# Optimization experiments

Measured on AMD Instinct MI355X. Metric: run time of the kernel, lower is better.

## Reference

```python
"""Hybrid bidirectional encoder layer (parallel gated branches, macaron SwiGLU, sandwich RMSNorm).

Each layer:
  x <- x + 1/2 * postnorm(SwiGLU_1(prenorm(x)))                     (macaron half-step FFN #1)
  u  = prenorm(x);  one combined projection u @ w_in, columns split into
       [conv x | conv B | conv C | q | k | v | mem q | 3 branch gates]
  branch A: short gated conv   y_A = P_A( B * dwconv3_centred( C * x_c ) )
  branch B: GQA self-attention, per-head RMS-normed q/k, 2-D axial rotary (row = t // GRID_W,
            col = t % GRID_W), bidirectional, swept in 128-query blocks; y_B = P_B(attn)
  branch C: 4-head cross-attention into 256 memory tokens;  y_C = P_C(attn)
  merged = sum_b sigmoid(gate_b(u)) * y_b ;  x <- x + postnorm(merged @ w_out)
  x <- x + 1/2 * postnorm(SwiGLU_2(prenorm(x)))                     (macaron half-step FFN #2)

Inputs: x_prompt (BATCH, SEQ, D_MODEL), x_sample (DEC_BATCH, DEC_SEQ, D_MODEL),
        mem_prompt (BATCH, 256, D_MODEL), mem_sample (DEC_BATCH, 256, D_MODEL), weights stacked over DEPTH.
Outputs: (y_prompt (BATCH, SEQ, D_MODEL), y_sample (DEC_BATCH, DEC_SEQ, D_MODEL)).
"""
import jax, jax.numpy as jnp
from jax import lax

D_MODEL = 1024
BATCH = 16
SEQ = 2048
DEPTH = 1
DEC_BATCH = 8
DEC_SEQ = 2048

D_CONV = 512
CONV_W = 3
N_HEADS = 16
N_KV_HEADS = 4
GROUP = N_HEADS // N_KV_HEADS
HEAD_DIM = 64
AXIS_DIM = HEAD_DIM // 2
ROPE_THETA = 10000.0
GRID_W = 64
Q_BLOCK = 128
N_MEM = 256
N_MEM_HEADS = 4
MEM_HEAD_DIM = 128
N_BRANCH = 3
D_FF = 2816
EPS = 1e-6
SPLIT_WIDTHS = (D_CONV, D_CONV, D_CONV, N_HEADS * HEAD_DIM, N_KV_HEADS * HEAD_DIM,
                N_KV_HEADS * HEAD_DIM, N_MEM_HEADS * MEM_HEAD_DIM, N_BRANCH * D_MODEL)
D_IN_PROJ = 3 * D_CONV + (N_HEADS + 2 * N_KV_HEADS) * HEAD_DIM + N_MEM_HEADS * MEM_HEAD_DIM + N_BRANCH * D_MODEL


def rmsnorm(x, g):
    xf = x.astype(jnp.float32)
    y = xf * lax.rsqrt(jnp.mean(xf * xf, axis=-1, keepdims=True) + EPS)
    return (y * g.astype(jnp.float32)).astype(x.dtype)


def swiglu(x, w1, w3, w2):
    return (jax.nn.silu(x @ w1) * (x @ w3)) @ w2


def axial_rope_tables(T):
    rows = T // GRID_W
    row = jnp.repeat(jnp.arange(rows), GRID_W).astype(jnp.float32)
    col = jnp.tile(jnp.arange(GRID_W), rows).astype(jnp.float32)
    inv = 1.0 / (ROPE_THETA ** (jnp.arange(0, AXIS_DIM, 2, dtype=jnp.float32) / AXIS_DIM))
    ang = jnp.concatenate([row[:, None] * inv, col[:, None] * inv], axis=-1)
    return jnp.cos(ang)[:, None, :], jnp.sin(ang)[:, None, :]


def apply_rope(x, cos, sin):
    xf = x.astype(jnp.float32)
    x1, x2 = xf[..., 0::2], xf[..., 1::2]
    out = jnp.stack([x1 * cos - x2 * sin, x1 * sin + x2 * cos], axis=-1)
    return out.reshape(x.shape).astype(x.dtype)


def self_attention(q, k, v):
    B, T = q.shape[0], q.shape[1]
    nblk = T // Q_BLOCK
    qb = q.reshape(B, nblk, Q_BLOCK, N_KV_HEADS, GROUP, HEAD_DIM).transpose(1, 0, 2, 3, 4, 5)
    scale = HEAD_DIM ** -0.5

    def one_block(qblk):
        s = jnp.einsum('bqkgd,bskd->bkgqs', qblk, k).astype(jnp.float32) * scale
        p = jax.nn.softmax(s, axis=-1).astype(v.dtype)
        return jnp.einsum('bkgqs,bskd->bqkgd', p, v)

    o = lax.map(one_block, qb)
    return o.transpose(1, 0, 2, 3, 4, 5).reshape(B, T, N_HEADS * HEAD_DIM)


def memory_attention(qm, mem, mem_norm, w_mem_kv):
    B, T = qm.shape[0], qm.shape[1]
    M = mem.shape[1]
    kv = rmsnorm(mem, mem_norm) @ w_mem_kv
    km, vm = jnp.split(kv, 2, axis=-1)
    km = km.reshape(B, M, N_MEM_HEADS, MEM_HEAD_DIM)
    vm = vm.reshape(B, M, N_MEM_HEADS, MEM_HEAD_DIM)
    qh = qm.reshape(B, T, N_MEM_HEADS, MEM_HEAD_DIM)
    s = jnp.einsum('bqhd,bmhd->bhqm', qh, km).astype(jnp.float32) * (MEM_HEAD_DIM ** -0.5)
    p = jax.nn.softmax(s, axis=-1).astype(vm.dtype)
    return jnp.einsum('bhqm,bmhd->bqhd', p, vm).reshape(B, T, N_MEM_HEADS * MEM_HEAD_DIM)


def encoder_layer(x, mem, p):
    B, T, _ = x.shape
    h = rmsnorm(x, p['ffn1_pre'])
    x = x + 0.5 * rmsnorm(swiglu(h, p['ffn1_w1'], p['ffn1_w3'], p['ffn1_w2']), p['ffn1_post'])

    u = rmsnorm(x, p['mix_pre'])
    proj = u @ p['w_in']
    offs, acc = [], 0
    for w in SPLIT_WIDTHS[:-1]:
        acc += w
        offs.append(acc)
    cx, cb, cc, q, k, v, qm, g = jnp.split(proj, offs, axis=-1)

    z = cc * cx
    zp = jnp.pad(z, ((0, 0), (1, 1), (0, 0)))
    cw = p['conv_w']
    zc = zp[:, :-2] * cw[0] + zp[:, 1:-1] * cw[1] + zp[:, 2:] * cw[2] + p['conv_b']
    y_conv = (cb * zc) @ p['p_conv']

    q = rmsnorm(q.reshape(B, T, N_HEADS, HEAD_DIM), p['q_norm'])
    k = rmsnorm(k.reshape(B, T, N_KV_HEADS, HEAD_DIM), p['k_norm'])
    v = v.reshape(B, T, N_KV_HEADS, HEAD_DIM)
    cos, sin = axial_rope_tables(T)
    q = apply_rope(q, cos, sin)
    k = apply_rope(k, cos, sin)
    y_attn = self_attention(q, k, v) @ p['p_attn']

    y_mem = memory_attention(qm, mem, p['mem_norm'], p['w_mem_kv']) @ p['p_mem']

    gates = jax.nn.sigmoid(g + p['b_gate']).reshape(B, T, N_BRANCH, D_MODEL)
    merged = gates[:, :, 0] * y_conv + gates[:, :, 1] * y_attn + gates[:, :, 2] * y_mem
    x = x + rmsnorm(merged @ p['w_out'], p['mix_post'])

    h = rmsnorm(x, p['ffn2_pre'])
    x = x + 0.5 * rmsnorm(swiglu(h, p['ffn2_w1'], p['ffn2_w3'], p['ffn2_w2']), p['ffn2_post'])
    return x


def setup_inputs(seed: int = 0) -> dict:
    key = jax.random.key(seed)
    ks = iter(jax.random.split(key, 40))

    def nrm(shape, scale):
        return jax.random.normal(next(ks), shape, jnp.float32) * scale

    def gain(n):
        return 1.0 + nrm((DEPTH, n), 0.02)

    L, D = DEPTH, D_MODEL
    return {
        'x_prompt': nrm((BATCH, SEQ, D), 1.0),
        'x_sample': nrm((DEC_BATCH, DEC_SEQ, D), 1.0),
        'mem_prompt': nrm((BATCH, N_MEM, D), 1.0),
        'mem_sample': nrm((DEC_BATCH, N_MEM, D), 1.0),
        'ffn1_pre': gain(D),
        'ffn1_w1': nrm((L, D, D_FF), D ** -0.5),
        'ffn1_w3': nrm((L, D, D_FF), D ** -0.5),
        'ffn1_w2': nrm((L, D_FF, D), D_FF ** -0.5),
        'ffn1_post': gain(D),
        'mix_pre': gain(D),
        'w_in': nrm((L, D, D_IN_PROJ), D ** -0.5),
        'conv_w': nrm((L, CONV_W, D_CONV), CONV_W ** -0.5),
        'conv_b': nrm((L, D_CONV), 0.02),
        'p_conv': nrm((L, D_CONV, D), D_CONV ** -0.5),
        'q_norm': gain(HEAD_DIM),
        'k_norm': gain(HEAD_DIM),
        'p_attn': nrm((L, N_HEADS * HEAD_DIM, D), (N_HEADS * HEAD_DIM) ** -0.5),
        'mem_norm': gain(D),
        'w_mem_kv': nrm((L, D, 2 * N_MEM_HEADS * MEM_HEAD_DIM), D ** -0.5),
        'p_mem': nrm((L, N_MEM_HEADS * MEM_HEAD_DIM, D), (N_MEM_HEADS * MEM_HEAD_DIM) ** -0.5),
        'b_gate': nrm((L, N_BRANCH * D), 0.02),
        'w_out': nrm((L, D, D), D ** -0.5),
        'mix_post': gain(D),
        'ffn2_pre': gain(D),
        'ffn2_w1': nrm((L, D, D_FF), D ** -0.5),
        'ffn2_w3': nrm((L, D, D_FF), D ** -0.5),
        'ffn2_w2': nrm((L, D_FF, D), D_FF ** -0.5),
        'ffn2_post': gain(D),
    }


def reference(x_prompt, x_sample, mem_prompt, mem_sample,
              ffn1_pre, ffn1_w1, ffn1_w3, ffn1_w2, ffn1_post,
              mix_pre, w_in, conv_w, conv_b, p_conv, q_norm, k_norm, p_attn,
              mem_norm, w_mem_kv, p_mem, b_gate, w_out, mix_post,
              ffn2_pre, ffn2_w1, ffn2_w3, ffn2_w2, ffn2_post):
    params = {
        'ffn1_pre': ffn1_pre, 'ffn1_w1': ffn1_w1, 'ffn1_w3': ffn1_w3, 'ffn1_w2': ffn1_w2,
        'ffn1_post': ffn1_post, 'mix_pre': mix_pre, 'w_in': w_in, 'conv_w': conv_w,
        'conv_b': conv_b, 'p_conv': p_conv, 'q_norm': q_norm, 'k_norm': k_norm,
        'p_attn': p_attn, 'mem_norm': mem_norm, 'w_mem_kv': w_mem_kv, 'p_mem': p_mem,
        'b_gate': b_gate, 'w_out': w_out, 'mix_post': mix_post, 'ffn2_pre': ffn2_pre,
        'ffn2_w1': ffn2_w1, 'ffn2_w3': ffn2_w3, 'ffn2_w2': ffn2_w2, 'ffn2_post': ffn2_post,
    }
    y_prompt = x_prompt
    y_sample = x_sample
    for l in range(DEPTH):
        p = {name: arr[l] for name, arr in params.items()}
        y_prompt = encoder_layer(y_prompt, mem_prompt, p)
        y_sample = encoder_layer(y_sample, mem_sample, p)
    return (y_prompt, y_sample)
```

## Files before the change

### kernel.hip

```cpp
#include <hip/hip_runtime.h>
#include <hip/hip_cooperative_groups.h>
#include <cstdio>
#include <cstdint>
namespace pg8 {
#define PG8_LAS __attribute__((address_space(3)))
typedef unsigned short bf16_t;
typedef short bf16x8 __attribute__((ext_vector_type(8)));
typedef float f32x4 __attribute__((ext_vector_type(4)));
typedef unsigned u32x4 __attribute__((ext_vector_type(4)));
constexpr int BM = 256, BK = 64, HALF = 128, HTB = HALF * BK * 2  , STAGE_BYTES = 8 * HTB, NXCD = 8, WGM = 8;

__host__ __device__ __forceinline__ int lds_byte(int r, int c) { const int st = (r >> 4) * 2 + (c >> 5), rr = r & 15, cc = c & 31, ob = rr * 64 + cc * 2; return st * 1024 + (ob ^ (((ob >> 9) & 1) << 5)); }
__host__ __device__ __forceinline__ void stage_rc(int b, int& R, int& C) { const int st = b / 1024, sb = b % 1024, swz = sb ^ (((sb >> 9) & 1) << 5); R = (st >> 1) * 16 + swz / 64; C = (st & 1) * 32 + (swz % 64) / 2; }
__host__ __device__ __forceinline__ int perm32(int rho) { const int n = rho >> 4, i = rho & 15; return 8 * (i >> 2) + 4 * n + (i & 3); }

struct Unit { int pm, pn; };
struct Gemm { const bf16_t* A; const bf16_t* Bt; int M, N, K, lda; };

struct StaticOrder {
    int nM, nN, nwg, G, c;
    __host__ __device__ void init(int M, int N, int G_, int c_) { nM = M / BM; nN = N / BM; nwg = nM * nN; G = G_; c = c_; }
    __host__ __device__ bool next(int i, Unit& u) const {
        const long L = (long)i * G + c; if (L >= nwg) return false;
        int wgid = (int)L; { const int q = nwg / NXCD, r = nwg % NXCD, xcd = wgid % NXCD, off = wgid / NXCD; wgid = (xcd < r ? xcd * (q + 1) : r * (q + 1) + (xcd - r) * q) + off; }
// ... 285 lines not shown
  const bf16*ksrc=Kh+(long)lane*DM+wid*8;
  const bf16*vsrc=Vh+(long)(16*(wid&3)+(lane>>2))*DM+(wid>>2)*32+(lane&3)*8;
  const unsigned kdst=lds0+LDS_K+wid*1024, vdst=lds0+LDS_V+wid*1024;
  #define DMA_K(t,slot) glds16(ksrc+(long)(t)*KVBLK*DM,(unsigned)__builtin_amdgcn_readfirstlane(kdst+(slot)))
  #define DMA_V(t,slot) glds16(vsrc+(long)(t)*KVBLK*DM,(unsigned)__builtin_amdgcn_readfirstlane(vdst+(slot)))
  const int vb0=(int)(lds0+LDS_V)+((lane>>4)&1)*32+(lane&3)*8+(4*hi+((lane&15)>>2))*64;
  const char*Kbase=shm+LDS_K; bf16x8 kf[8];
  const lds_cptr shm3=(lds_cptr)shm; const lds_cptr kp0=shm3+LDS_K+hi*1024+r32*16; const lds_cptr vp0=shm3+LDS_V+((lane>>4)&1)*32+(lane&3)*8+(4*hi+((lane&15)>>2))*64;
  DMA_K(0,0);DMA_V(0,0);DMA_K(1,SLOTB);
  bf16x8 qr[4];
  #pragma unroll
  for(int d0=0;d0<4;++d0)qr[d0]=*reinterpret_cast<const bf16x8*>(&Qw[(long)r32*DM+d0*16+hi*8]);
  float mhat=0.f,l_reg=0.f;f32x16 o[2];o[0]=f32x16{};o[1]=f32x16{};f32x16 negm=f32x16{};asm volatile("":"+v"(negm));
  const int qrel=wid*QBLK+r32;
  #define CMASK(P0,P1,t) do{}while(0)
  bool resc=false;
  #define START(P0,P1) do{ const float rm=rowmax(P0,P1); resc=false; \
    { const float dl=rm; mhat=fadd_s(mhat,dl); \
      _Pragma("unroll") for(int r=0;r<16;++r){P0[r]=fsub_s(P0[r],dl);P1[r]=fsub_s(P1[r],dl);} \
      _Pragma("unroll") for(int r=0;r<16;++r)negm[r]=-mhat; asm volatile("":"+v"(negm)); } \
    _Pragma("unroll") for(int r=0;r<16;++r)P0[r]=__builtin_amdgcn_exp2f(P0[r]); }while(0)
  #define RESC() do{ if(resc){ asm volatile("s_waitcnt lgkmcnt(0)":::"memory"); \
      _Pragma("unroll") for(int d_=0;d_<2;++d_) _Pragma("unroll") for(int r=0;r<16;++r)o[d_][r]*=wsf[crow(r,hi)]; } }while(0)
  f32x16 pA0,pA1,pB0,pB1;
  int sl_prev=0,sl_cur=0,sl_next=SLOTB;
  #define ROT() do{sl_prev=sl_cur;sl_cur=sl_next;sl_next=(sl_next==(NSLOT-1)*SLOTB)?0:sl_next+SLOTB;}while(0)
  DMA_K(2,2*SLOTB);
  WAIT_BAR(3);
  qkt(pA0,pA1,Kbase,qr,negm,r32,hi);asm volatile("s_nop 15\n\ts_nop 7":"+v"(pA0),"+v"(pA1));CMASK(pA0,pA1,0);
  START(pA0,pA1);
  _Pragma("unroll") for(int r=0;r<16;++r)pA1[r]=__builtin_amdgcn_exp2f(pA1[r]);
  WAIT_BAR(0);
  DMA_K(3,0);DMA_V(1,SLOTB);
  ROT();
  kload8(kf,kp0+sl_cur);
  WAIT_BAR(2);
  s16x4 vlo[8],vhi[8]; u32x4 pw0,pw1,pw2,pw3;
  #define PKW(P,B) cvtpk_s(P[B],P[B+1])
  #define PAF(k) __builtin_bit_cast(bf16x8,pw##k)
  #define VFR(i) (bf16x8){vlo[i][0],vlo[i][1],vlo[i][2],vlo[i][3],vhi[i][0],vhi[i][1],vhi[i][2],vhi[i][3]}
  #define PIN(x) asm volatile("":"+v"(x))
  #define MX3(a,b,c) __builtin_fmaxf(__builtin_fmaxf((a),(b)),(c))
  #define GAPA(MF,A0,A1,A2,A3,W0,W1,PW) do{ MF; sacc+=A0; sacc+=A1; sacc+=A2; sacc+=A3; PIN(sacc); W0; W1; PIN(PW); SBAR(); }while(0)
  #define EX(v) __builtin_amdgcn_exp2f(v)
  #define GAPB(MF,X,B) do{ MF; X[B]=EX(X[B]); X[B+1]=EX(X[B+1]); X[B+2]=EX(X[B+2]); X[B+3]=EX(X[B+3]); PIN(X); SBAR(); }while(0)
  #define VRD(i) do{ vlo[i]=vtr(vp_+(((i)>>2)*4096+((i)&3)*1024)); vhi[i]=vtr(vp_+(((i)>>2)*4096+((i)&3)*1024+512)); }while(0)
  #define KRD(G,j) do{ if(G){ kload2(kf,kp0+sl_next,j); SBAR(); } }while(0)
  #define STEP(C0,C1,P0,P1,t,GK,GV,GL) do{ SBAR(); \
    const lds_cptr vp_=vp0+sl_prev; \
    VRD(0); SBAR(); float sacc=(P0[0]+P0[1]); \
    GAPA(C0=__builtin_amdgcn_mfma_f32_32x32x16_bf16(kf[0],qr[0],negm,0,0,0), P0[2],P0[3],P0[4],P0[5],     pw0[0]=PKW(P0,0), pw0[1]=PKW(P0,2), pw0); \
    VRD(4); SBAR(); GAPA(C1=__builtin_amdgcn_mfma_f32_32x32x16_bf16(kf[1],qr[0],negm,0,0,0), P0[6],P0[7],P0[8],P0[9],     pw0[2]=PKW(P0,4), pw0[3]=PKW(P0,6), pw0); \
    VRD(1); SBAR(); GAPA(C0=__builtin_amdgcn_mfma_f32_32x32x16_bf16(kf[2],qr[1],C0,0,0,0),   P0[10],P0[11],P0[12],P0[13], pw1[0]=PKW(P0,8), pw1[1]=PKW(P0,10), pw1); \
    VRD(5); SBAR(); GAPA(C1=__builtin_amdgcn_mfma_f32_32x32x16_bf16(kf[3],qr[1],C1,0,0,0),   P0[14],P0[15],P1[0],P1[1],   pw1[2]=PKW(P0,12),pw1[3]=PKW(P0,14), pw1); \
    VRD(2); SBAR(); GAPA(C0=__builtin_amdgcn_mfma_f32_32x32x16_bf16(kf[4],qr[2],C0,0,0,0),   P1[2],P1[3],P1[4],P1[5],     pw2[0]=PKW(P1,0), pw2[1]=PKW(P1,2), pw2); \
    VRD(6); SBAR(); GAPA(C1=__builtin_amdgcn_mfma_f32_32x32x16_bf16(kf[5],qr[2],C1,0,0,0),   P1[6],P1[7],P1[8],P1[9],     pw2[2]=PKW(P1,4), pw2[3]=PKW(P1,6), pw2); \
    VRD(3); SBAR(); GAPA(C0=__builtin_amdgcn_mfma_f32_32x32x16_bf16(kf[6],qr[3],C0,0,0,0),   P1[10],P1[11],P1[12],P1[13], pw3[0]=PKW(P1,8), pw3[1]=PKW(P1,10), pw3); \
    VRD(7); SBAR(); GAPA(C1=__builtin_amdgcn_mfma_f32_32x32x16_bf16(kf[7],qr[3],C1,0,0,0),   P1[14],P1[15],0.f,0.f,       pw3[2]=PKW(P1,12),pw3[3]=PKW(P1,14), pw3); \
    l_reg+=sacc; \
    if(GK){DMA_K((t)+3,sl_cur);} if(GV){DMA_V((t)+1,sl_next);} \
    CMASK(C0,C1,t); \
    { float a=MX3(C0[0],C0[1],C1[0]),b=MX3(C0[2],C0[3],C1[1]); a=MX3(a,C1[2],C1[3]); \
      _Pragma("unroll") for(int r=4;r<16;r+=4){a=MX3(a,C0[r],C0[r+1]);b=MX3(b,C0[r+2],C0[r+3]);a=MX3(a,C1[r],C1[r+1]);b=MX3(b,C1[r+2],C1[r+3]);} \
      float rm=__builtin_fmaxf(a,b); { auto rr=__builtin_amdgcn_permlane32_swap(__float_as_uint(rm),__float_as_uint(rm),false,false); rm=__builtin_fmaxf(__uint_as_float(rr[0]),__uint_as_float(rr[1])); } \
      resc=false; \
      if(__builtin_expect(__any(rm>(float)THRL),0)){ const float dl=__builtin_fmaxf(rm,0.f); mhat+=dl; \
        _Pragma("unroll") for(int r=0;r<16;++r){C0[r]-=dl;C1[r]-=dl;} \
        _Pragma("unroll") for(int r=0;r<16;++r)negm[r]=-mhat; asm volatile("":"+v"(negm)); \
        const float f=__builtin_amdgcn_exp2f(-dl); l_reg*=f; if(hi==0)wsf[r32]=f; resc=true; } } \
    SBAR(); \
    GAPB(o[0]=__builtin_amdgcn_mfma_f32_32x32x16_bf16(PAF(0),VFR(0),o[0],0,0,0), C0,0); \
    GAPB(o[1]=__builtin_amdgcn_mfma_f32_32x32x16_bf16(PAF(0),VFR(4),o[1],0,0,0), C0,4); \
    KRD(GL,0); GAPB(o[0]=__builtin_amdgcn_mfma_f32_32x32x16_bf16(PAF(1),VFR(1),o[0],0,0,0), C0,8); \
    KRD(GL,1); GAPB(o[1]=__builtin_amdgcn_mfma_f32_32x32x16_bf16(PAF(1),VFR(5),o[1],0,0,0), C0,12); \
    KRD(GL,2); GAPB(o[0]=__builtin_amdgcn_mfma_f32_32x32x16_bf16(PAF(2),VFR(2),o[0],0,0,0), C1,0); \
    KRD(GL,3); GAPB(o[1]=__builtin_amdgcn_mfma_f32_32x32x16_bf16(PAF(2),VFR(6),o[1],0,0,0), C1,4); \
    GAPB(o[0]=__builtin_amdgcn_mfma_f32_32x32x16_bf16(PAF(3),VFR(3),o[0],0,0,0), C1,8); \
    GAPB(o[1]=__builtin_amdgcn_mfma_f32_32x32x16_bf16(PAF(3),VFR(7),o[1],0,0,0), C1,12); \
    }while(0)
  int t=1;
  #undef CMASK
  #define CMASK(P0,P1,t) do{}while(0)
  for(;t+5<NT;t+=2){
    STEP(pB0,pB1,pA0,pA1,t,true,true,true);     WAIT_BAR(2); RESC(); ROT();
    STEP(pA0,pA1,pB0,pB1,t+1,true,true,true);   WAIT_BAR(2); RESC(); ROT();
  }
  #undef CMASK
  #define CMASK(P0,P1,t) do{}while(0)
  #define ENDW(tt) do{ if((tt)+3<NT){WAIT_BAR(2);} else if((tt)+2<NT){WAIT_BAR(1);} else {WAIT_BAR(0);} }while(0)
  for(;t+1<NT;t+=2){
    STEP(pB0,pB1,pA0,pA1,t,(t+3<NT),(t+1<NT),(t+1<NT));       ENDW(t);   RESC(); ROT();
    STEP(pA0,pA1,pB0,pB1,t+1,(t+4<NT),(t+2<NT),(t+2<NT));     ENDW(t+1); RESC(); ROT();
  }
  STEP(pB0,pB1,pA0,pA1,NT-1,false,false,false); RESC();
  { float sacc=pB0[0]+pB0[1]; _Pragma("unroll") for(int r=2;r<16;++r)sacc+=pB0[r]; _Pragma("unroll") for(int r=0;r<16;++r)sacc+=pB1[r]; l_reg+=sacc;
    pw0=(u32x4){PKW(pB0,0),PKW(pB0,2),PKW(pB0,4),PKW(pB0,6)};pw1=(u32x4){PKW(pB0,8),PKW(pB0,10),PKW(pB0,12),PKW(pB0,14)};pw2=(u32x4){PKW(pB1,0),PKW(pB1,2),PKW(pB1,4),PKW(pB1,6)};pw3=(u32x4){PKW(pB1,8),PKW(pB1,10),PKW(pB1,12),PKW(pB1,14)};
    SBAR(); pv(o,vb0+sl_cur,PAF(0),PAF(1),PAF(2),PAF(3)); }
  #undef PKW
  #undef PAF
  #undef VFR
  #undef PIN
  #undef MX3
  #undef GAPA
  #undef GAPB
  #undef EX
  #undef VRD
  #undef KRD
  #undef STEP
  #undef ENDW
  {auto rr=__builtin_amdgcn_permlane32_swap(__float_as_uint(l_reg),__float_as_uint(l_reg),false,false);l_reg=__uint_as_float(rr[0])+__uint_as_float(rr[1]);}
  if(hi==0)wsf[32+r32]=l_reg;asm volatile("s_waitcnt lgkmcnt(0)":::"memory");
  float rli[16];
  #pragma unroll
  for(int r=0;r<16;++r)rli[r]=__builtin_amdgcn_rcpf(wsf[32+crow(r,hi)]);
  bf16*Ow=O+(rowbase+q0+wid*QBLK)*DM+h*D;
  { bf16*stg=(bf16*)(shm+LDS_OST)+wid*2048;
    #pragma unroll
    for(int r=0;r<16;++r){const int orow=crow(r,hi);
      #pragma unroll
      for(int d0=0;d0<2;++d0)stg[orow*64+d0*32+r32]=__float2bfloat16(o[d0][r]*rli[r]);}
    asm volatile("s_waitcnt lgkmcnt(0)":::"memory");
    #pragma unroll
    for(int i=0;i<4;++i){const int row=i*8+(lane>>3),ch=lane&7; const u32x4 v=*(const u32x4*)(stg+row*64+ch*8); ATTN_STORE16(Ow+(long)row*DM+ch*8,v);} }
  asm volatile("s_waitcnt lgkmcnt(0)\n\ts_barrier":::"memory");
  #undef DMA_K
  #undef DMA_V
  #undef CMASK
  #undef START
  #undef RESC
  #undef ROT
}
constexpr int ATTN_LDS_BYTES=LDS_BYTES;
#undef SBAR
#undef WAIT_BAR
}

namespace cg = cooperative_groups;
#define GAS __attribute__((address_space(1)))
#define LAS __attribute__((address_space(3)))
typedef unsigned short bf16;
typedef unsigned v4u __attribute__((ext_vector_type(4)));
typedef unsigned v2u __attribute__((ext_vector_type(2)));
typedef float f32x4 __attribute__((ext_vector_type(4)));
typedef short bf16x8 __attribute__((ext_vector_type(8)));
typedef float f32x16 __attribute__((ext_vector_type(16)));
#define LDS_WAIT() asm volatile("s_waitcnt lgkmcnt(0)" ::: "memory")

constexpr int NWAVES = 8;
constexpr int DMODEL = 1024, SEQ = 2048, CHB = 8, CH = CHB * SEQ, NCH = 3, DFF = 2816, DPROJ = 6656, NMEM = 256;
constexpr int OFF_CX = 0, OFF_CB = 512, OFF_CC = 1024, OFF_Q = 1536, OFF_K = 2560, OFF_V = 2816, OFF_QM = 3072, OFF_G = 3584;
constexpr float EPS = 1e-6f;
constexpr float LOG2E_F = 1.4426950408889634f;
constexpr size_t MiB = 1u << 20;
constexpr size_t WS_TAB = 512 * 1024;
constexpr size_t WS_W13_1 = 2 * MiB, WS_W2_1 = 13 * MiB, WS_WIN = 19 * MiB, WS_PCONV = 32 * MiB, WS_PATTN = 33 * MiB, WS_PMEM = 35 * MiB, WS_WOUT = 36 * MiB, WS_WMKV = 38 * MiB;
constexpr size_t WS_W13_2 = 40 * MiB, WS_W2_2 = 51 * MiB, WS_MEMN = 57 * MiB, WS_KF = 69 * MiB, WS_VF = 75 * MiB;
constexpr size_t WS_A = 81 * MiB, WS_Y = 113 * MiB, WS_P = 145 * MiB, WS_MKVP = 353 * MiB, WS_END = 365 * MiB;
constexpr int LDS_BYTES = 131072 + 1024;
constexpr int NPHASE = 2 + 14 * NCH;

__device__ __forceinline__ float wave_sum(float v) {
#pragma unroll
    for (int o = 1; o < 64; o <<= 1) v += __shfl_xor(v, o);
    return v;
}
__device__ __forceinline__ float bflo(unsigned w) { return __uint_as_float(w << 16); }
__device__ __forceinline__ float bfhi(unsigned w) { return __uint_as_float(w & 0xffff0000u); }
__device__ __forceinline__ unsigned pk2(float lo, float hi) { return pg8::cvt_pk_bf16(lo, hi); }

__device__ __forceinline__ void tr_item(const float* W, int K, int N, bf16* WT, int mode, LAS float* scr, int item, int lane) {
    const int nblk = N / 32, kb = item / nblk, nb = item % nblk, k0 = 64 * kb, n0 = 32 * nb;
    const int drow = mode == 0 ? n0 : ((n0 >> 7) * 256 + (n0 & 127) + (mode == 2 ? 128 : 0));
#pragma unroll 8
    for (int i = 0; i < 32; ++i) { const int kk = 2 * i + (lane >> 5); scr[kk * 33 + (lane & 31)] = W[(size_t)(k0 + kk) * N + n0 + (lane & 31)]; }
    LDS_WAIT(); asm volatile("" ::: "memory");
    const int c = lane & 7;
#pragma unroll
    for (int j = 0; j < 4; ++j) { const int n = (lane >> 3) + 8 * j; const LAS float* s = scr + (8 * c) * 33 + n;
        v4u o; o.x = pk2(s[0 * 33], s[1 * 33]); o.y = pk2(s[2 * 33], s[3 * 33]); o.z = pk2(s[4 * 33], s[5 * 33]); o.w = pk2(s[6 * 33], s[7 * 33]);
        *(GAS v4u*)(WT + (size_t)(drow + n) * K + k0 + 8 * c) = o; }
    LDS_WAIT(); asm volatile("" ::: "memory");
}

__device__ __forceinline__ void row_job(const float* xin, const bf16* y, const float* gpost, float sc, const float* gnext, float* xout, bf16* hout, int nrows, int gw, int NGW, int lane) {
    for (int m = gw; m < nrows; m += NGW) {
        const GAS f32x4* xr = (const GAS f32x4*)(xin + (size_t)m * DMODEL) + lane;
        f32x4 v[4];
#pragma unroll
        for (int j = 0; j < 4; ++j) v[j] = xr[64 * j];
        if (y) {
            const GAS v2u* yr = (const GAS v2u*)(y + (size_t)m * DMODEL) + lane;
            f32x4 yv[4]; float ss = 0.f;
#pragma unroll
            for (int j = 0; j < 4; ++j) { const v2u w = yr[64 * j]; yv[j] = (f32x4){bflo(w.x), bfhi(w.x), bflo(w.y), bfhi(w.y)}; ss += (yv[j].x * yv[j].x + yv[j].y * yv[j].y) + (yv[j].z * yv[j].z + yv[j].w * yv[j].w); }
            const float rs = sc / sqrtf(wave_sum(ss) * (1.f / DMODEL) + EPS);
            GAS f32x4* xo = (GAS f32x4*)(xout + (size_t)m * DMODEL) + lane;
#pragma unroll
            for (int j = 0; j < 4; ++j) { const f32x4 g = *((const GAS f32x4*)gpost + lane + 64 * j); v[j] = v[j] + yv[j] * g * rs; xo[64 * j] = v[j]; }
        }
        if (gnext) {
            float ss = 0.f;
#pragma unroll
            for (int j = 0; j < 4; ++j) ss += (v[j].x * v[j].x + v[j].y * v[j].y) + (v[j].z * v[j].z + v[j].w * v[j].w);
            const float rs = 1.f / sqrtf(wave_sum(ss) * (1.f / DMODEL) + EPS);
            GAS v2u* ho = (GAS v2u*)(hout + (size_t)m * DMODEL) + lane;
#pragma unroll
            for (int j = 0; j < 4; ++j) { const f32x4 g = *((const GAS f32x4*)gnext + lane + 64 * j); const f32x4 o = v[j] * g * rs; v2u w; w.x = pk2(o.x, o.y); w.y = pk2(o.z, o.w); ho[64 * j] = w; }
        }
    }
}

__device__ __forceinline__ void norm_rope16(bf16* p, const float* gain, const float* tab, int t, int q4, float scale, bool act) {
    const v4u w0 = *(const GAS v4u*)p, w1 = *(const GAS v4u*)(p + 8);
    float x[16];
    x[0] = bflo(w0.x); x[1] = bfhi(w0.x); x[2] = bflo(w0.y); x[3] = bfhi(w0.y); x[4] = bflo(w0.z); x[5] = bfhi(w0.z); x[6] = bflo(w0.w); x[7] = bfhi(w0.w);
    x[8] = bflo(w1.x); x[9] = bfhi(w1.x); x[10] = bflo(w1.y); x[11] = bfhi(w1.y); x[12] = bflo(w1.z); x[13] = bfhi(w1.z); x[14] = bflo(w1.w); x[15] = bfhi(w1.w);
    float ss = 0.f;
#pragma unroll
    for (int i = 0; i < 16; ++i) ss += x[i] * x[i];
    ss += __shfl_xor(ss, 1); ss += __shfl_xor(ss, 2);
    const float rs = 1.f / sqrtf(ss * (1.f / 64.f) + EPS);
    const GAS f32x4* gp = (const GAS f32x4*)(gain + 16 * q4);
#pragma unroll
    for (int i = 0; i < 4; ++i) { const f32x4 g = gp[i]; x[4 * i] *= g.x * rs; x[4 * i + 1] *= g.y * rs; x[4 * i + 2] *= g.z * rs; x[4 * i + 3] *= g.w * rs; }
    const int pos = (q4 >> 1) ? (t & 63) : (t >> 6);
    const GAS f32x4* tb = (const GAS f32x4*)(tab + (size_t)(pos * 16 + 8 * (q4 & 1)) * 2);
#pragma unroll
    for (int i = 0; i < 4; ++i) { const f32x4 cs = tb[i];
        const float a0 = x[4 * i], b0 = x[4 * i + 1], a1 = x[4 * i + 2], b1 = x[4 * i + 3];
        x[4 * i] = (a0 * cs.x - b0 * cs.y) * scale; x[4 * i + 1] = (a0 * cs.y + b0 * cs.x) * scale;
        x[4 * i + 2] = (a1 * cs.z - b1 * cs.w) * scale; x[4 * i + 3] = (a1 * cs.w + b1 * cs.z) * scale; }
    if (act) {
        v4u o0, o1;
        o0.x = pk2(x[0], x[1]); o0.y = pk2(x[2], x[3]); o0.z = pk2(x[4], x[5]); o0.w = pk2(x[6], x[7]);
        o1.x = pk2(x[8], x[9]); o1.y = pk2(x[10], x[11]); o1.z = pk2(x[12], x[13]); o1.w = pk2(x[14], x[15]);
        *(GAS v4u*)p = o0; *(GAS v4u*)(p + 8) = o1;
    }
}
__device__ __forceinline__ void unpack8(const v4u w, float (&f)[8]) { f[0] = bflo(w.x); f[1] = bfhi(w.x); f[2] = bflo(w.y); f[3] = bfhi(w.y); f[4] = bflo(w.z); f[5] = bfhi(w.z); f[6] = bflo(w.w); f[7] = bfhi(w.w); }

__device__ __forceinline__ void postproj_phase(bf16* P, bf16* ACONV, const float* conv_w, const float* conv_b, const float* q_norm, const float* k_norm, const float* tab, int gw, int NGW, int lane) {
    const int ch = 8 * lane;
    float w0[8], w1[8], w2[8], bb[8];
#pragma unroll
    for (int i = 0; i < 2; ++i) { const f32x4 a = *(const GAS f32x4*)(conv_w + ch + 4 * i), b = *(const GAS f32x4*)(conv_w + 512 + ch + 4 * i), c = *(const GAS f32x4*)(conv_w + 1024 + ch + 4 * i), d = *(const GAS f32x4*)(conv_b + ch + 4 * i);
        w0[4 * i] = a.x; w0[4 * i + 1] = a.y; w0[4 * i + 2] = a.z; w0[4 * i + 3] = a.w; w1[4 * i] = b.x; w1[4 * i + 1] = b.y; w1[4 * i + 2] = b.z; w1[4 * i + 3] = b.w;
        w2[4 * i] = c.x; w2[4 * i + 1] = c.y; w2[4 * i + 2] = c.z; w2[4 * i + 3] = c.w; bb[4 * i] = d.x; bb[4 * i + 1] = d.y; bb[4 * i + 2] = d.z; bb[4 * i + 3] = d.w; }
    for (int m = gw; m < CH; m += NGW) {
        const int t = m & (SEQ - 1);
        bf16* pr = P + (size_t)m * DPROJ;
        const v4u z4 = (v4u){0u, 0u, 0u, 0u};
        const v4u cxw = *(const GAS v4u*)(pr + OFF_CX + ch), ccw = *(const GAS v4u*)(pr + OFF_CC + ch), cbw = *(const GAS v4u*)(pr + OFF_CB + ch);
        const v4u cxp = t > 0 ? *(const GAS v4u*)(pr - DPROJ + OFF_CX + ch) : z4, ccp = t > 0 ? *(const GAS v4u*)(pr - DPROJ + OFF_CC + ch) : z4;
        const v4u cxn = t < SEQ - 1 ? *(const GAS v4u*)(pr + DPROJ + OFF_CX + ch) : z4, ccn = t < SEQ - 1 ? *(const GAS v4u*)(pr + DPROJ + OFF_CC + ch) : z4;
        float a[8], b[8], zc[8], zp[8], zn[8], cb[8];
        unpack8(cxw, a); unpack8(ccw, b);
#pragma unroll
        for (int i = 0; i < 8; ++i) zc[i] = a[i] * b[i];
        unpack8(cxp, a); unpack8(ccp, b);
#pragma unroll
        for (int i = 0; i < 8; ++i) zp[i] = a[i] * b[i];
        unpack8(cxn, a); unpack8(ccn, b);
#pragma unroll
        for (int i = 0; i < 8; ++i) zn[i] = a[i] * b[i];
        unpack8(cbw, cb);
        float r[8];
#pragma unroll
        for (int i = 0; i < 8; ++i) r[i] = cb[i] * (w0[i] * zp[i] + w1[i] * zc[i] + w2[i] * zn[i] + bb[i]);
        v4u o; o.x = pk2(r[0], r[1]); o.y = pk2(r[2], r[3]); o.z = pk2(r[4], r[5]); o.w = pk2(r[6], r[7]);
        *(GAS v4u*)(ACONV + (size_t)m * 512 + ch) = o;
        norm_rope16(pr + OFF_Q + 16 * lane, q_norm, tab, t, lane & 3, 0.125f * LOG2E_F, true);
        { const bool act = lane < 16; const int kl = act ? lane : (lane & 15); norm_rope16(pr + OFF_K + 16 * kl, k_norm, tab, t, kl & 3, 1.0f, act); }
    }
}

__device__ __forceinline__ void memattn_unit(bf16* P, const bf16* KFb, const bf16* VFb, int b, int h, int q0, int wid, int lane) {
    const int r32 = lane & 31, hi = lane >> 5;
    bf16* qbase = P + (size_t)(b * SEQ + q0 + 32 * wid) * DPROJ + OFF_QM + h * 128;
    const bf16* qrow = qbase + (size_t)r32 * DPROJ + 8 * hi;
    bf16x8 qf[8];
#pragma unroll
    for (int d0 = 0; d0 < 8; ++d0) qf[d0] = *(const GAS bf16x8*)(qrow + 16 * d0);
    f32x16 s[8];
#pragma unroll
    for (int kb = 0; kb < 8; ++kb) { f32x16 acc = {};
#pragma unroll
        for (int d0 = 0; d0 < 8; ++d0) { const bf16x8 kf = *(const GAS bf16x8*)(KFb + (size_t)(((kb * 8 + d0) * 64 + lane) * 8)); acc = __builtin_amdgcn_mfma_f32_32x32x16_bf16(kf, qf[d0], acc, 0, 0, 0); }
        s[kb] = acc; }
    float mx = -INFINITY;
#pragma unroll
    for (int kb = 0; kb < 8; ++kb)
#pragma unroll
        for (int r = 0; r < 16; ++r) mx = fmaxf(mx, s[kb][r]);
    mx = fmaxf(mx, __shfl_xor(mx, 32));
    const float sc = 0.08838834764831845f * LOG2E_F, ms = mx * sc;
    float l = 0.f;
#pragma unroll
    for (int kb = 0; kb < 8; ++kb)
#pragma unroll
        for (int r = 0; r < 16; ++r) { const float p = __builtin_amdgcn_exp2f(s[kb][r] * sc - ms); s[kb][r] = p; l += p; }
    l += __shfl_xor(l, 32);
    const float rl = 1.f / l;
    f32x16 o[4] = {};
#pragma unroll
    for (int kb = 0; kb < 8; ++kb)
#pragma unroll
        for (int half = 0; half < 2; ++half) {
            v4u pw; pw.x = pk2(s[kb][8 * half] * rl, s[kb][8 * half + 1] * rl); pw.y = pk2(s[kb][8 * half + 2] * rl, s[kb][8 * half + 3] * rl);
            pw.z = pk2(s[kb][8 * half + 4] * rl, s[kb][8 * half + 5] * rl); pw.w = pk2(s[kb][8 * half + 6] * rl, s[kb][8 * half + 7] * rl);
            const bf16x8 pf = __builtin_bit_cast(bf16x8, pw);
#pragma unroll
            for (int db = 0; db < 4; ++db) { const bf16x8 vf = *(const GAS bf16x8*)(VFb + (size_t)((((kb * 2 + half) * 4 + db) * 64 + lane) * 8)); o[db] = __builtin_amdgcn_mfma_f32_32x32x16_bf16(pf, vf, o[db], 0, 0, 0); }
        }
#pragma unroll
    for (int db = 0; db < 4; ++db)
#pragma unroll
        for (int r = 0; r < 16; r += 1) { const int q = (r & 3) + 8 * (r >> 2) + 4 * hi; const unsigned w = pk2(o[db][r], o[db][r]);
            *(GAS bf16*)(qbase + (size_t)q * DPROJ + 32 * db + r32) = (bf16)(w & 0xffffu); }
}

__device__ __forceinline__ void mkv_relayout(const bf16* MKVP, bf16* KF, bf16* VF, int gtid, int nthr) {
    for (int idx = gtid; idx < 96 * 8192; idx += nthr) {
        const int bh = idx >> 13, r = idx & 8191, isV = r >> 12, p = r & 4095, b = bh >> 2, h = bh & 3, ln = p & 63, kb = p >> 9;
        const bf16* src = MKVP + (size_t)(b * NMEM) * DMODEL + (isV ? 512 : 0) + h * 128;
        if (!isV) { const int d0 = (p >> 6) & 7, key = 32 * kb + (ln & 31), d = 16 * d0 + 8 * (ln >> 5);
            *(GAS v4u*)(KF + (size_t)bh * 32768 + p * 8) = *(const GAS v4u*)(src + (size_t)key * DMODEL + d);
        } else { const int db = (p >> 6) & 3, half = (p >> 8) & 1, g = ln >> 5, d = 32 * db + (ln & 31); const bf16* sp = src + (size_t)(32 * kb + 16 * half + 4 * g) * DMODEL + d;
            unsigned e[8];
#pragma unroll
            for (int j = 0; j < 8; ++j) e[j] = *(const GAS bf16*)(sp + (size_t)((j & 3) + 8 * (j >> 2)) * DMODEL);
            v4u o; o.x = e[0] | (e[1] << 16); o.y = e[2] | (e[3] << 16); o.z = e[4] | (e[5] << 16); o.w = e[6] | (e[7] << 16);
            *(GAS v4u*)(VF + (size_t)bh * 32768 + p * 8) = o; }
    }
}

struct Args { const float* in[28]; float* out; unsigned char* ws; int ph_lo, ph_hi, nt, pad; };

__global__ void __launch_bounds__(NWAVES * 64, 2) fwd_megakernel(Args a) {
    extern __shared__ __attribute__((aligned(16))) unsigned char lds[];
    cg::grid_group grid = cg::this_grid();
    LAS unsigned char* ldsl = (LAS unsigned char*)lds;
    const int tid = threadIdx.x, lane = tid & 63, wave = __builtin_amdgcn_readfirstlane(tid >> 6);
    const int G = gridDim.x, bx = blockIdx.x;
    const int vcu = (G % 8 == 0) ? (bx % 8) * (G / 8) + bx / 8 : bx;
    const int gw = vcu * NWAVES + wave, NGW = G * NWAVES;
    unsigned char* ws = a.ws;
    bf16* const BUF_A = (bf16*)(ws + WS_A); bf16* const BUF_Y = (bf16*)(ws + WS_Y); bf16* const BUF_P = (bf16*)(ws + WS_P);
    float* const TAB = (float*)(ws + WS_TAB);

    const int tid0 = tid;
    for (int ph = a.ph_lo; ph < a.ph_hi; ++ph) {
        int tidl = tid0; asm volatile("" : "+v"(tidl));
        const int tid = tidl, lane = tid & 63;
        int c = 0, k = -1;
        if (ph >= 2) { c = (ph - 2) / 14; k = (ph - 2) % 14; }
        const float* xin_c = c < 2 ? a.in[0] + (size_t)c * CH * DMODEL : a.in[1];
        float* out_c = a.out + (size_t)c * CH * DMODEL;

#ifndef DIS_PRO
        if (ph == 0) {
            LAS float* scr = (LAS float*)(ldsl + wave * 16384);
            constexpr int I_UP = (DMODEL / 64) * (DFF / 32), I_DN = (DFF / 64) * (DMODEL / 32), I_IN = (DMODEL / 64) * (DPROJ / 32), I_SQ = (DMODEL / 64) * (DMODEL / 32), I_HF = (512 / 64) * (DMODEL / 32);
            constexpr int NITEMS = 4 * I_UP + 2 * I_DN + I_IN + 3 * I_SQ + 2 * I_HF;
            for (int it = gw; it < NITEMS; it += NGW) {
                int r = it;
                if (r < I_UP) { tr_item(a.in[5], DMODEL, DFF, (bf16*)(ws + WS_W13_1), 1, scr, r, lane); continue; } r -= I_UP;
                if (r < I_UP) { tr_item(a.in[6], DMODEL, DFF, (bf16*)(ws + WS_W13_1), 2, scr, r, lane); continue; } r -= I_UP;
                if (r < I_UP) { tr_item(a.in[24], DMODEL, DFF, (bf16*)(ws + WS_W13_2), 1, scr, r, lane); continue; } r -= I_UP;
                if (r < I_UP) { tr_item(a.in[25], DMODEL, DFF, (bf16*)(ws + WS_W13_2), 2, scr, r, lane); continue; } r -= I_UP;
                if (r < I_DN) { tr_item(a.in[7], DFF, DMODEL, (bf16*)(ws + WS_W2_1), 0, scr, r, lane); continue; } r -= I_DN;
                if (r < I_DN) { tr_item(a.in[26], DFF, DMODEL, (bf16*)(ws + WS_W2_2), 0, scr, r, lane); continue; } r -= I_DN;
                if (r < I_IN) { tr_item(a.in[10], DMODEL, DPROJ, (bf16*)(ws + WS_WIN), 0, scr, r, lane); continue; } r -= I_IN;
                if (r < I_SQ) { tr_item(a.in[16], DMODEL, DMODEL, (bf16*)(ws + WS_PATTN), 0, scr, r, lane); continue; } r -= I_SQ;
                if (r < I_SQ) { tr_item(a.in[21], DMODEL, DMODEL, (bf16*)(ws + WS_WOUT), 0, scr, r, lane); continue; } r -= I_SQ;
                if (r < I_SQ) { tr_item(a.in[18], DMODEL, DMODEL, (bf16*)(ws + WS_WMKV), 0, scr, r, lane); continue; } r -= I_SQ;
                if (r < I_HF) { tr_item(a.in[13], 512, DMODEL, (bf16*)(ws + WS_PCONV), 0, scr, r, lane); continue; } r -= I_HF;
                tr_item(a.in[19], 512, DMODEL, (bf16*)(ws + WS_PMEM), 0, scr, r, lane);
            }
            if (bx == 0) {
                for (int e = tid; e < 1024; e += NWAVES * 64) { const int pos = e >> 4, f = e & 15;
                    const float inv = __builtin_amdgcn_exp2f(-(float)f * (13.287712379549449f / 16.0f));
                    const float rev = (float)pos * inv * 0.15915494309189535f; const float fr_ = rev - floorf(rev);
                    TAB[2 * e] = __builtin_amdgcn_cosf(fr_); TAB[2 * e + 1] = __builtin_amdgcn_sinf(fr_); }
            }
        }
#endif
#ifndef DIS_ROW
        if (k == 2 && c == 0) mkv_relayout((const bf16*)(ws + WS_MKVP), (bf16*)(ws + WS_KF), (bf16*)(ws + WS_VF), gw * 64 + lane, NGW * 64);
        if (ph == 0 || k == 2 || k == 10 || k == 13) {
            const int njobs = ph == 0 ? 3 : (k == 13 ? 2 : 1);
            for (int job = 0; job < njobs; ++job) {
                const float* xin = nullptr; const bf16* y = nullptr; const float* gpost = nullptr; float sc = 1.f; const float* gnext = nullptr; float* xout = nullptr; bf16* hout = nullptr; int nrows = CH;
                if (ph == 0) {
                    if (job == 0) { xin = a.in[0]; gnext = a.in[4]; hout = BUF_A; }
                    else if (job == 1) { xin = a.in[2]; gnext = a.in[17]; hout = (bf16*)(ws + WS_MEMN); nrows = 16 * NMEM; }
                    else { xin = a.in[3]; gnext = a.in[17]; hout = (bf16*)(ws + WS_MEMN) + (size_t)16 * NMEM * DMODEL; nrows = 8 * NMEM; }
                } else if (k == 2) { xin = xin_c; y = BUF_Y; gpost = a.in[8]; sc = 0.5f; gnext = a.in[9]; xout = out_c; hout = BUF_A; }
                else if (k == 10) { xin = out_c; y = BUF_Y; gpost = a.in[22]; sc = 1.0f; gnext = a.in[23]; xout = out_c; hout = BUF_A; }
                else if (job == 0) { xin = out_c; y = BUF_Y; gpost = a.in[27]; sc = 0.5f; xout = out_c; }
                else { if (c + 1 >= NCH) break; xin = (c + 1) < 2 ? a.in[0] + (size_t)(c + 1) * CH * DMODEL : a.in[1]; gnext = a.in[4]; hout = BUF_A; }
                row_job(xin, y, gpost, sc, gnext, xout, hout, nrows, gw, NGW, lane);
            }
        }
#endif
#ifndef DIS_UP
        if (k == 0 || k == 11) {
            pg8::Gemm g{BUF_A, (const bf16*)(ws + (k == 0 ? WS_W13_1 : WS_W13_2)), CH, 2 * DFF, DMODEL, DMODEL}; pg8::StaticOrder S; S.init(g.M, g.N, G, bx);
            pg8::EpiSwiGLU E{BUF_P, DFF};
            pg8::gemm_phase<pg8::EpiSwiGLU, pg8::StaticOrder, true, true>(ldsl, g, S, E);
        }
#endif
#ifndef DIS_STORE
        if (ph == 1 || k == 1 || k == 3 || k == 9 || k == 12) {
            pg8::Gemm g; pg8::EpiStore E;
            if (ph == 1) { g = pg8::Gemm{(const bf16*)(ws + WS_MEMN), (const bf16*)(ws + WS_WMKV), 24 * NMEM, DMODEL, DMODEL, DMODEL}; E = pg8::EpiStore{(bf16*)(ws + WS_MKVP), DMODEL, nullptr, 1 << 20}; }
            else if (k == 3) { g = pg8::Gemm{BUF_A, (const bf16*)(ws + WS_WIN), CH, DPROJ, DMODEL, DMODEL}; E = pg8::EpiStore{BUF_P, DPROJ, a.in[20], OFF_G / 256}; }
            else if (k == 9) { g = pg8::Gemm{BUF_A, (const bf16*)(ws + WS_WOUT), CH, DMODEL, DMODEL, DMODEL}; E = pg8::EpiStore{BUF_Y, DMODEL, nullptr, 1 << 20}; }
            else { g = pg8::Gemm{BUF_P, (const bf16*)(ws + (k == 1 ? WS_W2_1 : WS_W2_2)), CH, DMODEL, DFF, DFF}; E = pg8::EpiStore{BUF_Y, DMODEL, nullptr, 1 << 20}; }
            pg8::StaticOrder S; S.init(g.M, g.N, G, bx);
            pg8::gemm_phase<pg8::EpiStore, pg8::StaticOrder, true, true>(ldsl, g, S, E);
        }
#endif
#ifndef DIS_PP
        if (k == 4) postproj_phase(BUF_P, BUF_Y, a.in[11], a.in[12], a.in[14], a.in[15], TAB, gw, NGW, lane);
#endif
        if (k == 5) {
#ifndef DIS_ATTN
            for (int u = vcu; u < CHB * 16 * (SEQ / 256); u += G) {
                const int hs = u >> 8, rest = u & 255, bk = rest >> 3, b = bk >> 2, kvh = bk & 3, qb = rest & 7;
                attn_body::attn_unit<8>(b, kvh * 4 + hs, kvh, qb, a.nt, (const attn_body::bf16*)(BUF_P + OFF_Q), (const attn_body::bf16*)(BUF_P + OFF_K), (const attn_body::bf16*)(BUF_P + OFF_V), (attn_body::bf16*)(BUF_P + OFF_Q), (char*)lds);
            }
#endif
#ifndef DIS_MEM
            for (int u = vcu; u < CHB * 4 * (SEQ / 256); u += G) {
                const int bh = u >> 3, b = bh >> 2, h = bh & 3, q0 = 256 * (u & 7); const size_t fo = (size_t)((c * CHB + b) * 4 + h) * 32768;
                memattn_unit(BUF_P, (const bf16*)(ws + WS_KF) + fo, (const bf16*)(ws + WS_VF) + fo, b, h, q0, wave, lane);
            }
#endif
        }
#ifndef DIS_GATE
        if (k >= 6 && k <= 8) {
            pg8::Gemm g;
            if (k == 6) g = pg8::Gemm{BUF_Y, (const bf16*)(ws + WS_PCONV), CH, DMODEL, 512, 512};
            else if (k == 7) g = pg8::Gemm{BUF_P + OFF_Q, (const bf16*)(ws + WS_PATTN), CH, DMODEL, DMODEL, DPROJ};
            else g = pg8::Gemm{BUF_P + OFF_QM, (const bf16*)(ws + WS_PMEM), CH, DMODEL, 512, DPROJ};
            pg8::EpiGate E{BUF_P + OFF_G + (k - 6) * DMODEL, DPROJ, BUF_A, DMODEL, k == 6 ? 1 : 0};
            pg8::StaticOrder S; S.init(g.M, g.N, G, bx);
            pg8::gemm_phase<pg8::EpiGate, pg8::StaticOrder, true, true>(ldsl, g, S, E);
        }
#endif
        const bool seam = !(ph == 1 || k == 6 || k == 7);
        if (seam && ph + 1 < a.ph_hi) grid.sync();
    }
}

#ifndef MK_MULTI
#define MK_MULTI 0
#endif
extern "C" void kernel_launch(void* const* d_in, const int* in_sizes, int n_in, void* d_out, int out_size, void* d_ws, size_t ws_size, hipStream_t stream) {
    static int grid = 0;
    if (grid == 0) {
        if (n_in != 28 || out_size != NCH * CH * DMODEL || ws_size < WS_END) { fprintf(stderr, "kernel_launch: unexpected shapes (n_in %d, out %d, ws %zu); nothing launched\n", n_in, out_size, ws_size); grid = -1; return; }
        int dev = 0, cus = 0, per_cu = 0;
        hipGetDevice(&dev); hipDeviceGetAttribute(&cus, hipDeviceAttributeMultiprocessorCount, dev);
        if (hipFuncSetAttribute((const void*)fwd_megakernel, hipFuncAttributeMaxDynamicSharedMemorySize, LDS_BYTES) != hipSuccess) { fprintf(stderr, "kernel_launch: hipFuncSetAttribute failed\n"); grid = -1; return; }
        if (hipOccupancyMaxActiveBlocksPerMultiprocessor(&per_cu, (const void*)fwd_megakernel, NWAVES * 64, LDS_BYTES) != hipSuccess || per_cu < 1) { fprintf(stderr, "kernel_launch: occupancy query gave %d\n", per_cu); per_cu = 1; }
        (void)hipGetLastError();
        grid = cus * per_cu;
        fprintf(stderr, "kernel_launch: grid %d (cus %d x %d)\n", grid, cus, per_cu);
    }
    if (grid < 0) return;
    Args a{};
    for (int i = 0; i < 28; ++i) a.in[i] = (const float*)d_in[i];
    a.out = (float*)d_out; a.ws = (unsigned char*)d_ws; a.nt = SEQ / 64; a.pad = 0;
#if MK_MULTI
    for (int p = 0; p < NPHASE; ++p) { a.ph_lo = p; a.ph_hi = p + 1; hipLaunchKernelGGL(fwd_megakernel, dim3(grid), dim3(NWAVES * 64), LDS_BYTES, stream, a); }
#else
    a.ph_lo = 0; a.ph_hi = NPHASE;
    void* args[] = {&a};
    hipError_t e = hipLaunchCooperativeKernel((const void*)fwd_megakernel, dim3(grid), dim3(NWAVES * 64), args, LDS_BYTES, stream);
    if (e != hipSuccess) fprintf(stderr, "cooperative launch failed: %s (grid %d)\n", hipGetErrorString(e), grid);
#endif
}
```

Baseline: 4.584 ms.

## Replace cooperative grid sync with hierarchical per-XCD atomic barrier

Adds a two-level grid barrier: blocks first arrive on a per-XCD counter in workspace, then one leader per XCD joins a top-level counter, and the others spin on a per-XCD generation word. It replaces cg grid.sync for every phase seam after phase 0, aiming to cut cross-die atomic traffic and barrier latency. The barrier state is cleared by a memset before each launch. It relies on spin loops with a timeout escape, which risks silent desynchronisation if the cap is hit, and adds extra release/acquire fences.

```diff
diff --git a/kernel.hip b/kernel.hip
--- a/kernel.hip
+++ b/kernel.hip
@@ -461,6 +461,7 @@
 constexpr float EPS = 1e-6f;
 constexpr float LOG2E_F = 1.4426950408889634f;
 constexpr size_t MiB = 1u << 20;
+constexpr size_t WS_BAR = 0, WS_BAR_BYTES = 16384;
 constexpr size_t WS_TAB = 512 * 1024;
 constexpr size_t WS_W13_1 = 2 * MiB, WS_W2_1 = 13 * MiB, WS_WIN = 19 * MiB, WS_PCONV = 32 * MiB, WS_PATTN = 33 * MiB, WS_PMEM = 35 * MiB, WS_WOUT = 36 * MiB, WS_WMKV = 38 * MiB;
 constexpr size_t WS_W13_2 = 40 * MiB, WS_W2_2 = 51 * MiB, WS_MEMN = 57 * MiB, WS_KF = 69 * MiB, WS_VF = 75 * MiB;
@@ -628,6 +629,74 @@
             *(GAS bf16*)(qbase + (size_t)q * DPROJ + 32 * db + r32) = (bf16)(w & 0xffffu); }
 }
 
+#define XB_TMO      128
+#define XB_XCNT(j)  (256  + 64 * (j))
+#define XB_XSUB(j)  (1280 + 64 * (j))
+#define XB_XGEN(j)  (2304 + 64 * (j))
+#define XB_TOP      3328
+#define XB_TOPGEN   3392
+#define XCD_BAR_WORDS 3456
+#define XB_SPIN_CAP (1u << 18)
+
+__device__ __forceinline__ unsigned xb_ld(unsigned* p)              { return __hip_atomic_load(p, __ATOMIC_RELAXED, __HIP_MEMORY_SCOPE_AGENT); }
+__device__ __forceinline__ unsigned xb_add(unsigned* p, unsigned v) { return __hip_atomic_fetch_add(p, v, __ATOMIC_RELAXED, __HIP_MEMORY_SCOPE_AGENT); }
+__device__ __forceinline__ unsigned xb_xcc_id() { return (unsigned)__builtin_amdgcn_s_getreg((3 << 11) | 20) & 0xFu; }
+#define XB_SPIN(cond, bar) do { unsigned _sp = 0; while (cond) { __builtin_amdgcn_s_sleep(1); \
+    if ((++_sp & 255u) == 0u) { if (xb_ld(&(bar)[XB_TMO])) break; if (_sp > XB_SPIN_CAP) { atomicAdd(&(bar)[XB_TMO], 1u); break; } } } } while (0)
+
+struct XcdBarrier {
+    unsigned* bar; unsigned x;
+    volatile LAS unsigned* st;
+};
+
+__device__ __forceinline__ XcdBarrier xcd_barrier_post(unsigned* bar, volatile LAS unsigned* st) {
+    XcdBarrier b; b.bar = bar; b.x = xb_xcc_id(); b.st = st;
+    if (threadIdx.x == 0) (void)xb_add(&bar[XB_XCNT(b.x)], 1u);
+    return b;
+}
+__device__ __forceinline__ void xcd_barrier_complete(unsigned* bar, unsigned x, unsigned& nloc, unsigned& nx) {
+    const unsigned G = gridDim.x * gridDim.y * gridDim.z;
+    unsigned sum, cnt, mine, sp = 0u;
+    for (;;) {
+        sum = 0u; cnt = 0u; mine = 0u;
+#pragma unroll
+        for (unsigned j = 0; j < 16; ++j) { const unsigned c = xb_ld(&bar[XB_XCNT(j)]); sum += c; cnt += (c > 0u) ? 1u : 0u; mine = (j == x) ? c : mine; }
+        if (sum == G) break;
+        __builtin_amdgcn_s_sleep(1);
+        if ((++sp & 255u) == 0u) { if (xb_ld(&bar[XB_TMO])) break; if (sp > XB_SPIN_CAP) { atomicAdd(&bar[XB_TMO], 1u); break; } }
+    }
+    nloc = mine > 0u ? mine : 1u; nx = cnt > 0u ? cnt : 1u;
+}
+
+__device__ __forceinline__ void xcd_barrier(const XcdBarrier& b) {
+    asm volatile("s_waitcnt vmcnt(0)" ::: "memory");
+    __syncthreads();
+    if (threadIdx.x == 0) {
+        unsigned* bar = b.bar;
+        __builtin_amdgcn_s_waitcnt(0);
+        unsigned nloc = b.st[0], nx = b.st[1];
+        if (nloc == 0u) { xcd_barrier_complete(bar, b.x, nloc, nx); b.st[0] = nloc; b.st[1] = nx; }
+        const unsigned old = xb_add(&bar[XB_XSUB(b.x)], 1u);
+        const unsigned gen = old / nloc;
+        if (old + 1u == (gen + 1u) * nloc) {
+            __builtin_amdgcn_fence(__ATOMIC_RELEASE, "agent");
+            asm volatile("s_waitcnt vmcnt(0)" ::: "memory");
+            const unsigned og = xb_add(&bar[XB_TOP], 1u);
+            const unsigned tg = og / nx;
+            if (og + 1u == (tg + 1u) * nx) xb_add(&bar[XB_TOPGEN], 1u);
+            else XB_SPIN(xb_ld(&bar[XB_TOPGEN]) == tg, bar);
+            __builtin_amdgcn_fence(__ATOMIC_ACQUIRE, "agent");
+            xb_add(&bar[XB_XGEN(b.x)], 1u);
+            asm volatile("s_waitcnt vmcnt(0)" ::: "memory");
+        } else {
+            XB_SPIN(xb_ld(&bar[XB_XGEN(b.x)]) == gen, bar);
+            __builtin_amdgcn_fence(__ATOMIC_ACQUIRE, "agent");
+            asm volatile("s_waitcnt vmcnt(0)" ::: "memory");
+        }
+    }
+    __syncthreads();
+}
+
 __device__ __forceinline__ void mkv_relayout(const bf16* MKVP, bf16* KF, bf16* VF, int gtid, int nthr) {
     for (int idx = gtid; idx < 96 * 8192; idx += nthr) {
         const int bh = idx >> 13, r = idx & 8191, isV = r >> 12, p = r & 4095, b = bh >> 2, h = bh & 3, ln = p & 63, kb = p >> 9;
@@ -656,6 +725,10 @@
     unsigned char* ws = a.ws;
     bf16* const BUF_A = (bf16*)(ws + WS_A); bf16* const BUF_Y = (bf16*)(ws + WS_Y); bf16* const BUF_P = (bf16*)(ws + WS_P);
     float* const TAB = (float*)(ws + WS_TAB);
+    volatile LAS unsigned* bst = (volatile LAS unsigned*)(ldsl + 131072);
+    if (threadIdx.x < 4) bst[threadIdx.x] = 0u;
+    __syncthreads();
+    const XcdBarrier xbar = xcd_barrier_post((unsigned*)(ws + WS_BAR), bst);
 
     const int tid0 = tid;
     for (int ph = a.ph_lo; ph < a.ph_hi; ++ph) {
@@ -759,7 +832,7 @@
         }
 #endif
         const bool seam = !(ph == 1 || k == 6 || k == 7);
-        if (seam && ph + 1 < a.ph_hi) grid.sync();
+        if (seam && ph + 1 < a.ph_hi) { if (ph == 0) grid.sync(); else xcd_barrier(xbar); }
     }
 }
 
@@ -779,6 +852,7 @@
         fprintf(stderr, "kernel_launch: grid %d (cus %d x %d)\n", grid, cus, per_cu);
     }
     if (grid < 0) return;
+    if (hipMemsetAsync((char*)d_ws + WS_BAR, 0, WS_BAR_BYTES, stream) != hipSuccess) { fprintf(stderr, "kernel_launch: memset failed\n"); return; }
     Args a{};
     for (int i = 0; i < 28; ++i) a.in[i] = (const float*)d_in[i];
     a.out = (float*)d_out; a.ws = (unsigned char*)d_ws; a.nt = SEQ / 64; a.pad = 0;
```

Result: faster. 3.994 ms (-12.9%).
